# Optimization experiments

Hardware: AMD Instinct MI355X
Metric: run time of the kernel (lower is better)

The kernel has to match this reference:

```python
"""Hybrid parallel-branch decoder block (Griffin-style gated merge) with two causal token mixers.

Each layer does the following.
  xn = RMSNorm(x)
  One combined input projection of xn is split column-wise into: the MLA query latent, the MLA KV latent,
  the MLA decoupled rotary key, the differential-attention q/k/v, and the two branch gate pre-activations.
  Branch A is multi-head latent attention (DeepSeek-V3 style): low-rank q / kv latents, each RMSNormed and
  up-projected, plus a decoupled rotary key shared by all heads.
  Branch B is differential attention: (softmax(q1 k1^T) - lambda * softmax(q2 k2^T)) V, followed by a per-head
  RMSNorm and a (1 - lambda_init) scale. Partial rotary is applied to the first quarter of each head dim.
  Each branch is projected to D_MODEL, gated by sigmoid(xn W_g + b) per channel, summed, then passed through
  one output projection and added to the residual.
  A pre-RMSNorm dense SwiGLU FFN follows with a residual add.
After the last layer a final RMSNorm is applied.

Inputs: x (BATCH, SEQ, D_MODEL) float32; positions (BATCH, SEQ) int32; per-layer weights stacked on a
leading DEPTH axis. Output: (BATCH, SEQ, D_MODEL).
"""
import math
import jax, jax.numpy as jnp
from jax import lax
import numpy as np

D_MODEL = 1024
BATCH = 2
SEQ = 8192
DEPTH = 1

ROPE_THETA = 500000.0
NORM_EPS = 1e-6
BLOCK_Q = 128
MLA_HEADS = 8
MLA_NOPE_DIM = 64
MLA_ROPE_DIM = 32
MLA_QK_DIM = MLA_NOPE_DIM + MLA_ROPE_DIM
MLA_V_DIM = 64
MLA_Q_RANK = 384
MLA_KV_RANK = 256
MLA_WIDTH = MLA_HEADS * MLA_V_DIM
DIFF_HEADS = 4
DIFF_HEAD_DIM = 64
DIFF_V_DIM = 2 * DIFF_HEAD_DIM
DIFF_ROT_DIM = DIFF_HEAD_DIM // 4
DIFF_QK_WIDTH = DIFF_HEADS * 2 * DIFF_HEAD_DIM
DIFF_WIDTH = DIFF_HEADS * DIFF_V_DIM
N_BRANCHES = 2
IN_SIZES = (MLA_Q_RANK, MLA_KV_RANK, MLA_ROPE_DIM, DIFF_QK_WIDTH, DIFF_QK_WIDTH, DIFF_WIDTH, N_BRANCHES * D_MODEL)
IN_WIDTH = MLA_Q_RANK + MLA_KV_RANK + MLA_ROPE_DIM + 2 * DIFF_QK_WIDTH + DIFF_WIDTH + N_BRANCHES * D_MODEL
FFN_HIDDEN = ((-(-8 * D_MODEL // 3) + 255) // 256) * 256


def rmsnorm(x, g):
    xf = x.astype(jnp.float32)
    y = xf * lax.rsqrt(jnp.mean(xf * xf, axis=-1, keepdims=True) + NORM_EPS)
    return (y * g.astype(jnp.float32)).astype(x.dtype)


def apply_rope(x, positions, rot_dim):
    """Rotate-half rotary on the first rot_dim dims of x [B, S, ..., D]; positions [B, S]."""
    half = rot_dim // 2
    inv_freq = jnp.exp(-math.log(ROPE_THETA) * jnp.arange(half, dtype=jnp.float32) * (2.0 / rot_dim))
    ang = positions.astype(jnp.float32)[..., None] * inv_freq
    ang = ang.reshape(ang.shape[:2] + (1,) * (x.ndim - 3) + (half,))
    cos, sin = jnp.cos(ang), jnp.sin(ang)
    xr = x[..., :rot_dim].astype(jnp.float32)
    x1, x2 = xr[..., :half], xr[..., half:]
    rot = jnp.concatenate([x1 * cos - x2 * sin, x2 * cos + x1 * sin], axis=-1).astype(x.dtype)
    return jnp.concatenate([rot, x[..., rot_dim:]], axis=-1)


def causal_attention(q, k, v):
    """Causal softmax attention swept over 128-query blocks. q,k [B,S,H,Dk], v [B,S,H,Dv] -> [B,S,H,Dv]."""
    B, S, H, Dk = q.shape
    Dv = v.shape[-1]
    nb = S // BLOCK_Q
    scale = Dk ** -0.5
    qb = q.reshape(B, nb, BLOCK_Q, H, Dk).transpose(1, 0, 2, 3, 4)
    kpos = jnp.arange(S)

    def one_block(args):
        qi, i = args
        s = jnp.einsum('bqhd,bkhd->bhqk', qi, k).astype(jnp.float32) * scale
        qpos = i * BLOCK_Q + jnp.arange(BLOCK_Q)
        s = jnp.where(kpos[None, :] <= qpos[:, None], s, -jnp.inf)
        p = jax.nn.softmax(s, axis=-1).astype(v.dtype)
        return jnp.einsum('bhqk,bkhd->bqhd', p, v)

    out = lax.map(one_block, (qb, jnp.arange(nb)))
    return out.transpose(1, 0, 2, 3, 4).reshape(B, S, H, Dv)


def setup_inputs(seed: int = 0) -> dict:
    key = jax.random.key(seed)
    ks = jax.random.split(key, 24)

    def dense(k, fan_in, fan_out):
        return jax.random.normal(k, (DEPTH, fan_in, fan_out), jnp.float32) * fan_in ** -0.5

    def gain(k, n):
        return 1.0 + 0.02 * jax.random.normal(k, (DEPTH, n), jnp.float32)

    def small(k, n, s):
        return s * jax.random.normal(k, (DEPTH, n), jnp.float32)

    x = jax.random.normal(ks[0], (BATCH, SEQ, D_MODEL), jnp.float32)
    positions = jnp.broadcast_to(jnp.arange(SEQ, dtype=jnp.int32)[None, :], (BATCH, SEQ))
    return {
        "x": x,
        "positions": positions,
        "norm_mix_g": gain(ks[1], D_MODEL),
        "w_in": dense(ks[2], D_MODEL, IN_WIDTH),
        "b_gate": small(ks[3], N_BRANCHES * D_MODEL, 0.1),
        "mla_q_norm_g": gain(ks[4], MLA_Q_RANK),
        "mla_w_uq": dense(ks[5], MLA_Q_RANK, MLA_HEADS * MLA_QK_DIM),
        "mla_kv_norm_g": gain(ks[6], MLA_KV_RANK),
        "mla_w_ukv": dense(ks[7], MLA_KV_RANK, MLA_HEADS * (MLA_NOPE_DIM + MLA_V_DIM)),
        "diff_lambda_q1": small(ks[8], DIFF_HEAD_DIM, 0.1),
        "diff_lambda_k1": small(ks[9], DIFF_HEAD_DIM, 0.1),
        "diff_lambda_q2": small(ks[10], DIFF_HEAD_DIM, 0.1),
        "diff_lambda_k2": small(ks[11], DIFF_HEAD_DIM, 0.1),
        "diff_subln_g": gain(ks[12], DIFF_V_DIM),
        "w_branch_mla": dense(ks[13], MLA_WIDTH, D_MODEL),
        "w_branch_diff": dense(ks[14], DIFF_WIDTH, D_MODEL),
        "w_out": dense(ks[15], D_MODEL, D_MODEL),
        "norm_ffn_g": gain(ks[16], D_MODEL),
        "w_ffn_gate": dense(ks[17], D_MODEL, FFN_HIDDEN),
        "w_ffn_up": dense(ks[18], D_MODEL, FFN_HIDDEN),
        "w_ffn_down": dense(ks[19], FFN_HIDDEN, D_MODEL),
        "norm_final_g": 1.0 + 0.02 * jax.random.normal(ks[20], (D_MODEL,), jnp.float32),
    }


def reference(x, positions, norm_mix_g, w_in, b_gate, mla_q_norm_g, mla_w_uq, mla_kv_norm_g, mla_w_ukv,
              diff_lambda_q1, diff_lambda_k1, diff_lambda_q2, diff_lambda_k2, diff_subln_g,
              w_branch_mla, w_branch_diff, w_out, norm_ffn_g, w_ffn_gate, w_ffn_up, w_ffn_down, norm_final_g):
    B, S, _ = x.shape
    split_idx = [int(v) for v in np.cumsum(IN_SIZES)[:-1]]
    for l in range(DEPTH):
        xn = rmsnorm(x, norm_mix_g[l])
        proj = jnp.einsum('bsd,de->bse', xn, w_in[l])
        q_lat, kv_lat, k_rope, dq, dk, dv, gate_pre = jnp.split(proj, split_idx, axis=-1)

        q = jnp.einsum('bsr,re->bse', rmsnorm(q_lat, mla_q_norm_g[l]), mla_w_uq[l])
        q = q.reshape(B, S, MLA_HEADS, MLA_QK_DIM)
        q_nope, q_pe = q[..., :MLA_NOPE_DIM], apply_rope(q[..., MLA_NOPE_DIM:], positions, MLA_ROPE_DIM)
        kv = jnp.einsum('bsr,re->bse', rmsnorm(kv_lat, mla_kv_norm_g[l]), mla_w_ukv[l])
        kv = kv.reshape(B, S, MLA_HEADS, MLA_NOPE_DIM + MLA_V_DIM)
        k_nope, v_mla = kv[..., :MLA_NOPE_DIM], kv[..., MLA_NOPE_DIM:]
        k_pe = apply_rope(k_rope[:, :, None, :], positions, MLA_ROPE_DIM)
        q_mla = jnp.concatenate([q_nope, q_pe], axis=-1)
        k_mla = jnp.concatenate([k_nope, jnp.broadcast_to(k_pe, (B, S, MLA_HEADS, MLA_ROPE_DIM))], axis=-1)
        o_mla = causal_attention(q_mla, k_mla, v_mla).reshape(B, S, MLA_WIDTH)

        dq = apply_rope(dq.reshape(B, S, DIFF_HEADS, 2, DIFF_HEAD_DIM), positions, DIFF_ROT_DIM)
        dk = apply_rope(dk.reshape(B, S, DIFF_HEADS, 2, DIFF_HEAD_DIM), positions, DIFF_ROT_DIM)
        dv = dv.reshape(B, S, DIFF_HEADS, DIFF_V_DIM)
        o1 = causal_attention(dq[..., 0, :], dk[..., 0, :], dv)
        o2 = causal_attention(dq[..., 1, :], dk[..., 1, :], dv)
        lambda_init = 0.8 - 0.6 * math.exp(-0.3 * l)
        lam = (jnp.exp(jnp.sum(diff_lambda_q1[l].astype(jnp.float32) * diff_lambda_k1[l].astype(jnp.float32)))
               - jnp.exp(jnp.sum(diff_lambda_q2[l].astype(jnp.float32) * diff_lambda_k2[l].astype(jnp.float32)))
               + lambda_init).astype(o1.dtype)
        o_diff = rmsnorm(o1 - lam * o2, diff_subln_g[l]) * (1.0 - lambda_init)
        o_diff = o_diff.reshape(B, S, DIFF_WIDTH)

        gates = jax.nn.sigmoid(gate_pre + b_gate[l])
        g_mla, g_diff = gates[..., :D_MODEL], gates[..., D_MODEL:]
        merged = (g_mla * jnp.einsum('bse,ed->bsd', o_mla, w_branch_mla[l])
                  + g_diff * jnp.einsum('bse,ed->bsd', o_diff, w_branch_diff[l]))
        x = x + jnp.einsum('bsd,de->bse', merged, w_out[l])

        hn = rmsnorm(x, norm_ffn_g[l])
        hid = jax.nn.silu(jnp.einsum('bsd,df->bsf', hn, w_ffn_gate[l])) * jnp.einsum('bsd,df->bsf', hn, w_ffn_up[l])
        x = x + jnp.einsum('bsf,fd->bsd', hid, w_ffn_down[l])
    return rmsnorm(x, norm_final_g)
```

## Files before the change

kernel.hip:

```cpp
#include <hip/hip_runtime.h>
#include <hip/hip_cooperative_groups.h>
#include <cstdio>
#include <cstdint>
namespace cg = cooperative_groups;
namespace pg8 {
#define PG8_LAS __attribute__((address_space(3)))
typedef unsigned short bf16_t;
typedef short bf16x8 __attribute__((ext_vector_type(8)));
typedef float f32x4 __attribute__((ext_vector_type(4)));
typedef unsigned u32x4 __attribute__((ext_vector_type(4)));
constexpr int BM = 256, BK = 64, HALF = 128, HTB = HALF * BK * 2  , STAGE_BYTES = 8 * HTB, NXCD = 8, WGM = 8;

__host__ __device__ __forceinline__ int lds_byte(int r, int c) { const int st = (r >> 4) * 2 + (c >> 5), rr = r & 15, cc = c & 31, ob = rr * 64 + cc * 2; return st * 1024 + (ob ^ (((ob >> 9) & 1) << 5)); }
__host__ __device__ __forceinline__ void stage_rc(int b, int& R, int& C) { const int st = b / 1024, sb = b % 1024, swz = sb ^ (((sb >> 9) & 1) << 5); R = (st >> 1) * 16 + swz / 64; C = (st & 1) * 32 + (swz % 64) / 2; }
__host__ __device__ __forceinline__ int perm32(int rho) { const int n = rho >> 4, i = rho & 15; return 8 * (i >> 2) + 4 * n + (i & 3); }

struct Unit { int pm, pn; };
struct Gemm { const bf16_t* A; const bf16_t* Bt; int M, N, K; };

struct StaticOrder {
    int nM, nN, nwg, G, c;
    __host__ __device__ void init(int M, int N, int G_, int c_) { nM = M / BM; nN = N / BM; nwg = nM * nN; G = G_; c = c_; }
    __host__ __device__ bool next(int i, Unit& u) const {
        const long L = (long)i * G + c; if (L >= nwg) return false;
// ... 273 lines not shown
                            const f32x4 c0 = *(const f32x4*)(tmc + (size_t)row * 16 + 8 * (fq & 1)), c1 = *(const f32x4*)(tmc + (size_t)row * 16 + 8 * (fq & 1) + 4);
                            const f32x4 s0 = *(const f32x4*)(tms + (size_t)row * 16 + 8 * (fq & 1)), s1 = *(const f32x4*)(tms + (size_t)row * 16 + 8 * (fq & 1) + 4);
                            f32x4 v0 = acc[ai][bj][m][0], v1 = acc[ai][bj][m][1];
#pragma unroll
                            for (int j = 0; j < 4; ++j) {
                                const float p0 = __shfl_xor(v0[j], 32), p1 = __shfl_xor(v1[j], 32);
                                if (fq < 2) { v0[j] = v0[j] * c0[j] - p0 * s0[j]; v1[j] = v1[j] * c1[j] - p1 * s1[j]; }
                                else { v0[j] = v0[j] * c0[j] + p0 * s0[j]; v1[j] = v1[j] * c1[j] + p1 * s1[j]; }
                            }
                            const v4u w = pack8(v0, v1);
#pragma unroll
                            for (int h = 0; h < 8; ++h) *(v4u*)(Km + (size_t)row * 768 + h * 96 + 64 + 8 * fq) = w;
                        }
                }
            }
        }
    }
};
struct EpiQup {
    static constexpr bool PERM = false, AFTER_DRAIN = false;
    bf16* Qm; const float *ssq, *tmc, *tms;
    __device__ __forceinline__ void operator()(const f32x4 (&acc)[2][2][4][2], const Unit& u, int wr, int wc, int fr, int fq) const {
        const int row0 = u.pm * 256 + wr * 64 + fr;
#pragma unroll
        for (int ai = 0; ai < 2; ++ai)
#pragma unroll
            for (int m = 0; m < 4; ++m) {
                const int row = row0 + ai * 128 + m * 16;
                const f32x4 pa = *(const f32x4*)(ssq + (size_t)row * 16), pb = *(const f32x4*)(ssq + (size_t)row * 16 + 4), pc = *(const f32x4*)(ssq + (size_t)row * 16 + 8);
                const float sq = ((pa[0] + pa[1]) + (pa[2] + pa[3])) + ((pb[0] + pb[1]) + (pb[2] + pb[3])) + ((pc[0] + pc[1]) + (pc[2] + pc[3]));
                const float rs = rsqrtf(sq * (1.f / 384.f) + EPS) * QS_M;
#pragma unroll
                for (int bj = 0; bj < 2; ++bj) {
                    const int gi = 8 * u.pn + 4 * bj + wc, part = gi % 3;
                    f32x4 v0 = acc[ai][bj][m][0] * rs, v1 = acc[ai][bj][m][1] * rs;
                    if (part == 2) {
                        const f32x4 c = *(const f32x4*)(tmc + (size_t)row * 16 + 4 * fq), s = *(const f32x4*)(tms + (size_t)row * 16 + 4 * fq);
                        const f32x4 o0 = v0 * c - v1 * s, o1 = v1 * c + v0 * s; v0 = o0; v1 = o1;
                    }
                    bf16* p = Qm + (size_t)row * 768 + 32 * gi + 4 * fq;
                    *(v2u*)p = pack4(v0); *(v2u*)(p + 16) = pack4(v1);
                }
                asm volatile("" ::: "memory");
            }
    }
};
struct EpiKVup {
    static constexpr bool PERM = false, AFTER_DRAIN = false;
    bf16 *Km, *VmT; const float* sskv;
    __device__ __forceinline__ void operator()(const f32x4 (&acc)[2][2][4][2], const Unit& u, int wr, int wc, int fr, int fq) const {
        const int row0 = u.pm * 256 + wr * 64 + fr;
#pragma unroll
        for (int ai = 0; ai < 2; ++ai)
#pragma unroll
            for (int m = 0; m < 4; ++m) {
                const int row = row0 + ai * 128 + m * 16; const int b = row >> 13, pos = row & (SEQ - 1), pp = (pos & ~15) | p16(pos & 15);
                const f32x4 pa = *(const f32x4*)(sskv + (size_t)row * 8), pb = *(const f32x4*)(sskv + (size_t)row * 8 + 4);
                const float rs = rsqrtf((((pa[0] + pa[1]) + (pa[2] + pa[3])) + ((pb[0] + pb[1]) + (pb[2] + pb[3]))) * (1.f / 256.f) + EPS);
#pragma unroll
                for (int bj = 0; bj < 2; ++bj) {
                    const int head = 2 * u.pn + bj;
                    const f32x4 v0 = acc[ai][bj][m][0] * rs, v1 = acc[ai][bj][m][1] * rs;
                    if (wc < 2) {
                        bf16* p = Km + (size_t)row * 768 + head * 96 + 32 * wc + 4 * fq;
                        *(v2u*)p = pack4(v0); *(v2u*)(p + 16) = pack4(v1);
                    } else {
                        bf16* base = VmT + ((size_t)((b * 8 + head) * 64 + 32 * (wc - 2) + 4 * fq)) * SEQ + pp;
#pragma unroll
                        for (int j = 0; j < 4; ++j) { base[(size_t)j * SEQ] = (bf16)f2bf(v0[j]); base[(size_t)(16 + j) * SEQ] = (bf16)f2bf(v1[j]); }
                    }
                }
                asm volatile("" ::: "memory");
            }
    }
};
template <int STEP> struct EpiBranch {
    static constexpr bool PERM = false, AFTER_DRAIN = false;
    const bf16* GATES; float* TMP; bf16* MERGED;
    __device__ __forceinline__ void operator()(const f32x4 (&acc)[2][2][4][2], const Unit& u, int wr, int wc, int fr, int fq) const {
        const int row0 = u.pm * 256 + wr * 64 + fr, col0 = u.pn * 256 + wc * 32 + 4 * fq;
#pragma unroll
        for (int ai = 0; ai < 2; ++ai)
#pragma unroll
            for (int m = 0; m < 4; ++m) {
                const int row = row0 + ai * 128 + m * 16;
#pragma unroll
                for (int bj = 0; bj < 2; ++bj)
#pragma unroll
                    for (int n = 0; n < 2; ++n) {
                        const int col = col0 + bj * 128 + n * 16;
                        const v2u gw = *(const v2u*)(GATES + (size_t)row * 2048 + STEP * 1024 + col);
                        const f32x4 g = {bf2f(gw.x & 0xffffu), bf2f(gw.x >> 16), bf2f(gw.y & 0xffffu), bf2f(gw.y >> 16)};
                        float* tp = TMP + (size_t)row * 1024 + col;
                        if (STEP == 0) *(f32x4*)tp = acc[ai][bj][m][n] * g;
                        else { const f32x4 t = *(const f32x4*)tp; *(v2u*)(MERGED + (size_t)row * 1024 + col) = pack4(t + acc[ai][bj][m][n] * g); }
                    }
            }
    }
};
struct EpiRes {
    static constexpr bool PERM = false, AFTER_DRAIN = false;
    const float* base; float* out; bf16* outb; float* ss;
    __device__ __forceinline__ void operator()(const f32x4 (&acc)[2][2][4][2], const Unit& u, int wr, int wc, int fr, int fq) const {
        const int row0 = u.pm * 256 + wr * 64 + fr, col0 = u.pn * 256 + wc * 32 + 4 * fq;
#pragma unroll
        for (int ai = 0; ai < 2; ++ai)
#pragma unroll
            for (int m = 0; m < 4; ++m) {
                const int row = row0 + ai * 128 + m * 16; float s = 0.f;
#pragma unroll
                for (int bj = 0; bj < 2; ++bj)
#pragma unroll
                    for (int n = 0; n < 2; ++n) {
                        const size_t off = (size_t)row * 1024 + col0 + bj * 128 + n * 16;
                        const f32x4 v = *(const f32x4*)(base + off) + acc[ai][bj][m][n];
                        s += (v[0] * v[0] + v[1] * v[1]) + (v[2] * v[2] + v[3] * v[3]);
                        *(f32x4*)(out + off) = v;
                        if (outb) *(v2u*)(outb + off) = pack4(v);
                    }
                s += __shfl_xor(s, 16); s += __shfl_xor(s, 32);
                if (fq == 0) ss[(size_t)row * 16 + u.pn * 4 + wc] = s;
            }
    }
};
struct EpiSwiglu {
    static constexpr bool PERM = true, AFTER_DRAIN = false;
    bf16* H; const float* ss1;
    __device__ __forceinline__ void operator()(const f32x4 (&acc)[2][2][4][2], const Unit& u, int wr, int wc, int fr, int fq) const {
        const int row0 = u.pm * 256 + wr * 64 + fr, col0 = u.pn * 128 + wc * 32 + 8 * fq;
#pragma unroll
        for (int ai = 0; ai < 2; ++ai)
#pragma unroll
            for (int m = 0; m < 4; ++m) {
                const int row = row0 + ai * 128 + m * 16;
                float sq = 0.f;
#pragma unroll
                for (int k = 0; k < 4; ++k) { const f32x4 p = *(const f32x4*)(ss1 + (size_t)row * 16 + 4 * k); sq += (p[0] + p[1]) + (p[2] + p[3]); }
                const float rs = rsqrtf(sq * (1.f / 1024.f) + EPS);
                f32x4 o[2];
#pragma unroll
                for (int n = 0; n < 2; ++n) {
                    const f32x4 g = acc[ai][0][m][n] * rs, up = acc[ai][1][m][n] * rs;
#pragma unroll
                    for (int j = 0; j < 4; ++j) o[n][j] = g[j] * sigmoidf_(g[j]) * up[j];
                }
                *(v4u*)(H + (size_t)row * FF + col0) = pack8(o[0], o[1]);
            }
    }
};

template <int DK, int DV>
__device__ __forceinline__ void attn_unit(LAS unsigned char* lds, const bf16* Qp, int ldq, const bf16* Kp, int ldk, const bf16* VTp, bf16* Op, int ldo, int qb) {
    constexpr int KC = DK / 8, KP = DK * 2 + 16, VP = 144, KTB = 64 * KP, BUF = KTB + DV * VP;
    constexpr int KCH = 64 * KC, VCH = DV * 8, NKL = (KCH + 511) / 512, NVL = VCH / 512, NDB = DV / 32;
    const int tid = threadIdx.x, lane = tid & 63, w = __builtin_amdgcn_readfirstlane(tid >> 6), q = lane & 31, hi = lane >> 5;
    const int q0 = qb * 256, NT = 4 * (qb + 1);
    bf16x8 qf[DK / 16];
    { const bf16* qrow = Qp + (size_t)(q0 + 32 * w + q) * ldq + 8 * hi;
#pragma unroll
      for (int c = 0; c < DK / 16; ++c) qf[c] = *(const bf16x8*)(qrow + 16 * c); }
    v4u kreg[NKL], vreg[NVL];
#define ATT_LOAD(t) do { \
    _Pragma("unroll") for (int i_ = 0; i_ < NKL; ++i_) { const int id_ = tid + 512 * i_; if ((KCH % 512 == 0) || id_ < KCH) { const int r_ = id_ / KC, c_ = id_ % KC; kreg[i_] = *(const v4u*)(Kp + (size_t)(64 * (t) + r_) * ldk + c_ * 8); } } \
    _Pragma("unroll") for (int i_ = 0; i_ < NVL; ++i_) { const int id_ = tid + 512 * i_; const int d_ = id_ >> 3, c_ = id_ & 7; vreg[i_] = *(const v4u*)(VTp + (size_t)d_ * SEQ + 64 * (t) + c_ * 8); } } while (0)
#define ATT_STORE(buf) do { \
    _Pragma("unroll") for (int i_ = 0; i_ < NKL; ++i_) { const int id_ = tid + 512 * i_; if ((KCH % 512 == 0) || id_ < KCH) { const int r_ = id_ / KC, c_ = id_ % KC; *(LAS v4u*)(lds + (buf) * BUF + r_ * KP + c_ * 16) = kreg[i_]; } } \
    _Pragma("unroll") for (int i_ = 0; i_ < NVL; ++i_) { const int id_ = tid + 512 * i_; const int d_ = id_ >> 3, c_ = id_ & 7; *(LAS v4u*)(lds + (buf) * BUF + KTB + d_ * VP + c_ * 16) = vreg[i_]; } } while (0)
    ATT_LOAD(0); ATT_STORE(0);
    __syncthreads();
    float mrun = -1e30f, lrun = 0.f;
    f32x16 o[NDB];
#pragma unroll
    for (int db = 0; db < NDB; ++db)
#pragma unroll
        for (int r = 0; r < 16; ++r) o[db][r] = 0.f;
    for (int t = 0; t < NT; ++t) {
        const int buf = t & 1;
        if (t + 1 < NT) ATT_LOAD(t + 1);
        const int tb = t - (NT - 4);
        if (tb < 0 || 64 * tb <= 32 * w + 31) {
            const LAS unsigned char* kb_ = lds + buf * BUF + q * KP + hi * 16;
            f32x16 s0, s1;
#pragma unroll
            for (int r = 0; r < 16; ++r) { s0[r] = 0.f; s1[r] = 0.f; }
#pragma unroll
            for (int c = 0; c < DK / 16; ++c) {
                const bf16x8 a0 = *(const LAS bf16x8*)(kb_ + c * 32), a1 = *(const LAS bf16x8*)(kb_ + 32 * KP + c * 32);
                s0 = __builtin_amdgcn_mfma_f32_32x32x16_bf16(a0, qf[c], s0, 0, 0, 0);
                s1 = __builtin_amdgcn_mfma_f32_32x32x16_bf16(a1, qf[c], s1, 0, 0, 0);
            }
            if (tb >= 0) {
                const int qrel = 32 * w + q, kb0 = 64 * tb + 4 * hi;
#pragma unroll
                for (int r = 0; r < 16; ++r) { const int kv = kb0 + (r & 3) + 8 * (r >> 2); if (kv > qrel) s0[r] = -INFINITY; if (kv + 32 > qrel) s1[r] = -INFINITY; }
            }
            float mx = fmaxf(s0[0], s1[0]);
#pragma unroll
            for (int r = 1; r < 16; ++r) mx = fmaxf(mx, fmaxf(s0[r], s1[r]));
            mx = fmaxf(mx, __shfl_xor(mx, 32));
            const float mn = fmaxf(mrun, mx), alpha = __builtin_amdgcn_exp2f(mrun - mn); mrun = mn;
            float ps = 0.f;
#pragma unroll
            for (int r = 0; r < 16; ++r) { s0[r] = __builtin_amdgcn_exp2f(s0[r] - mn); s1[r] = __builtin_amdgcn_exp2f(s1[r] - mn); ps += s0[r] + s1[r]; }
            lrun = lrun * alpha + ps;
#pragma unroll
            for (int db = 0; db < NDB; ++db)
#pragma unroll
                for (int r = 0; r < 16; ++r) o[db][r] *= alpha;
            const LAS unsigned char* vb_ = lds + buf * BUF + KTB + q * VP + hi * 16;
#pragma unroll
            for (int c4 = 0; c4 < 4; ++c4) {
                v4u pw; const int b8 = 8 * (c4 & 1);
                if (c4 < 2) { pw.x = cvt_pk_bf16(s0[b8 + 0], s0[b8 + 1]); pw.y = cvt_pk_bf16(s0[b8 + 2], s0[b8 + 3]); pw.z = cvt_pk_bf16(s0[b8 + 4], s0[b8 + 5]); pw.w = cvt_pk_bf16(s0[b8 + 6], s0[b8 + 7]); }
                else        { pw.x = cvt_pk_bf16(s1[b8 + 0], s1[b8 + 1]); pw.y = cvt_pk_bf16(s1[b8 + 2], s1[b8 + 3]); pw.z = cvt_pk_bf16(s1[b8 + 4], s1[b8 + 5]); pw.w = cvt_pk_bf16(s1[b8 + 6], s1[b8 + 7]); }
                const bf16x8 pb = __builtin_bit_cast(bf16x8, pw);
#pragma unroll
                for (int db = 0; db < NDB; ++db) {
                    const bf16x8 va = *(const LAS bf16x8*)(vb_ + db * 32 * VP + c4 * 32);
                    o[db] = __builtin_amdgcn_mfma_f32_32x32x16_bf16(va, pb, o[db], 0, 0, 0);
                }
            }
        }
        if (t + 1 < NT) ATT_STORE(buf ^ 1);
        __syncthreads();
    }
#undef ATT_LOAD
#undef ATT_STORE
    lrun += __shfl_xor(lrun, 32);
    const float inv = 1.f / lrun;
    bf16* orow = Op + (size_t)(q0 + 32 * w + q) * ldo + 4 * hi;
#pragma unroll
    for (int db = 0; db < NDB; ++db)
#pragma unroll
        for (int g = 0; g < 4; ++g) {
            const f32x4 v = {o[db][4 * g] * inv, o[db][4 * g + 1] * inv, o[db][4 * g + 2] * inv, o[db][4 * g + 3] * inv};
            *(v2u*)(orow + 32 * db + 8 * g) = pack4(v);
        }
}

__device__ __forceinline__ void tr_item(const float* W, int Nsrc, int src0, const float* g, bf16* WT, int Kdim, int dst_row0, int k0, LAS float* scr, int lane) {
#pragma unroll 8
    for (int i = 0; i < 32; ++i) { const int kk = 2 * i + (lane >> 5); float v = 0.f; if (src0 >= 0) { v = W[(size_t)(k0 + kk) * Nsrc + src0 + (lane & 31)]; if (g) v *= g[k0 + kk]; } scr[kk * 33 + (lane & 31)] = v; }
    LDS_WAIT(); asm volatile("" ::: "memory");
    const int c = lane & 7;
#pragma unroll
    for (int j = 0; j < 4; ++j) { const int n = (lane >> 3) + 8 * j; const LAS float* s = scr + (8 * c) * 33 + n;
        v4u o; o.x = pk2(s[0 * 33], s[1 * 33]); o.y = pk2(s[2 * 33], s[3 * 33]); o.z = pk2(s[4 * 33], s[5 * 33]); o.w = pk2(s[6 * 33], s[7 * 33]);
        *(v4u*)(WT + (size_t)(dst_row0 + n) * Kdim + k0 + 8 * c) = o; }
    LDS_WAIT(); asm volatile("" ::: "memory");
}
__device__ __forceinline__ int inproj_src(int pc) {
    if (pc < 512) return 672 + pc;
    if (pc < 1024) return 1184 + (pc - 512);
    if (pc < 1536) return 1696 + (pc - 1024);
    if (pc < 3584) return 2208 + (pc - 1536);
    if (pc < 3968) return pc - 3584;
    if (pc < 4224) return 384 + (pc - 3968);
    if (pc < 4256) return 640 + (pc - 4224);
    return -1;
}

typedef unsigned v4u_xb __attribute__((ext_vector_type(4)));
#define XB_TMO      128
#define XB_XCNT(j)  (256  + 64 * (j))
#define XB_XSUB(j)  (1280 + 64 * (j))
#define XB_XGEN(j)  (2304 + 64 * (j))
#define XB_TOP      3328
#define XB_TOPGEN   3392
#define XCD_BAR_WORDS 3456
#define XB_SPIN_CAP (1u << 18)

__device__ __forceinline__ unsigned xb_ld(unsigned* p)              { return __hip_atomic_load(p, __ATOMIC_RELAXED, __HIP_MEMORY_SCOPE_AGENT); }
__device__ __forceinline__ unsigned xb_add(unsigned* p, unsigned v) { return __hip_atomic_fetch_add(p, v, __ATOMIC_RELAXED, __HIP_MEMORY_SCOPE_AGENT); }
__device__ __forceinline__ unsigned xb_xcc_id() { return (unsigned)__builtin_amdgcn_s_getreg((3 << 11) | 20) & 0xFu; }
#define XB_SPIN(cond, bar) do { unsigned _sp = 0; while (cond) { __builtin_amdgcn_s_sleep(1); \
    if ((++_sp & 255u) == 0u) { if (xb_ld(&(bar)[XB_TMO])) break; if (_sp > XB_SPIN_CAP) { atomicAdd(&(bar)[XB_TMO], 1u); break; } } } } while (0)

struct XcdBarrier {
    unsigned* bar; unsigned x;
    volatile LAS unsigned* st;
};

__device__ __forceinline__ XcdBarrier xcd_barrier_post(unsigned* bar, volatile LAS unsigned* st) {
    XcdBarrier b; b.bar = bar; b.x = xb_xcc_id(); b.st = st;
    if (threadIdx.x == 0) (void)xb_add(&bar[XB_XCNT(b.x)], 1u);
    return b;
}
__device__ __forceinline__ void xcd_barrier_complete(unsigned* bar, unsigned x, unsigned& nloc, unsigned& nx) {
    const unsigned G = gridDim.x * gridDim.y * gridDim.z;
    unsigned sum, cnt, mine, sp = 0u;
    for (;;) {
        sum = 0u; cnt = 0u; mine = 0u;
#pragma unroll
        for (unsigned j = 0; j < 16; ++j) { const unsigned c = xb_ld(&bar[XB_XCNT(j)]); sum += c; cnt += (c > 0u) ? 1u : 0u; mine = (j == x) ? c : mine; }
        if (sum == G) break;
        __builtin_amdgcn_s_sleep(1);
        if ((++sp & 255u) == 0u) { if (xb_ld(&bar[XB_TMO])) break; if (sp > XB_SPIN_CAP) { atomicAdd(&bar[XB_TMO], 1u); break; } }
    }
    nloc = mine > 0u ? mine : 1u; nx = cnt > 0u ? cnt : 1u;
}

__device__ __forceinline__ void xcd_barrier(const XcdBarrier& b) {
    asm volatile("s_waitcnt vmcnt(0)" ::: "memory");
    __syncthreads();
    if (threadIdx.x == 0) {
        unsigned* bar = b.bar;
        __builtin_amdgcn_s_waitcnt(0);
        unsigned nloc = b.st[0], nx = b.st[1];
        if (nloc == 0u) { xcd_barrier_complete(bar, b.x, nloc, nx); b.st[0] = nloc; b.st[1] = nx; }
        const unsigned old = xb_add(&bar[XB_XSUB(b.x)], 1u);
        const unsigned gen = old / nloc;
        if (old + 1u == (gen + 1u) * nloc) {
            __builtin_amdgcn_fence(__ATOMIC_RELEASE, "agent");
            asm volatile("s_waitcnt vmcnt(0)" ::: "memory");
            const unsigned og = xb_add(&bar[XB_TOP], 1u);
            const unsigned tg = og / nx;
            if (og + 1u == (tg + 1u) * nx) xb_add(&bar[XB_TOPGEN], 1u);
            else XB_SPIN(xb_ld(&bar[XB_TOPGEN]) == tg, bar);
            __builtin_amdgcn_fence(__ATOMIC_ACQUIRE, "agent");
            xb_add(&bar[XB_XGEN(b.x)], 1u);
            asm volatile("s_waitcnt vmcnt(0)" ::: "memory");
        } else {
            XB_SPIN(xb_ld(&bar[XB_XGEN(b.x)]) == gen, bar);
            __builtin_amdgcn_fence(__ATOMIC_ACQUIRE, "agent");
            asm volatile("s_waitcnt vmcnt(0)" ::: "memory");
        }
    }
    __syncthreads();
}

#define GRID_SYNC() xcd_barrier(xbar)
struct Args {
    const float* x; const int* positions; const float *norm_mix_g, *w_in, *b_gate, *mla_q_norm_g, *mla_w_uq, *mla_kv_norm_g, *mla_w_ukv;
    const float *lq1, *lk1, *lq2, *lk2, *subln_g, *w_branch_mla, *w_branch_diff, *w_out, *norm_ffn_g, *w_ffn_gate, *w_ffn_up, *w_ffn_down, *norm_final_g;
    float* out; unsigned char* ws;
};

__global__ void __launch_bounds__(512, 2) fwd_megakernel(Args a) {
    extern __shared__ __attribute__((aligned(16))) unsigned char lds_raw[];
    LAS unsigned char* lds = (LAS unsigned char*)lds_raw;
    cg::grid_group grid = cg::this_grid();
    const int tid = threadIdx.x, lane = tid & 63, wave = __builtin_amdgcn_readfirstlane(tid >> 6);
    const int G = gridDim.x, bx = blockIdx.x;
    const int vcu = (G % 8 == 0) ? (bx % 8) * (G / 8) + bx / 8 : bx;
    const int gw = vcu * 8 + wave, NGW = G * 8;
    unsigned char* ws = a.ws;
    for (int u_ = tid; u_ < 64; u_ += 512) ((LAS unsigned*)(lds + 131072))[u_] = 0u;
    __syncthreads();
    grid.sync();
    XcdBarrier xbar = xcd_barrier_post((unsigned*)(ws + WS_SS) + 4096, (volatile LAS unsigned*)(lds + 131072 + 32));
    float* ssq = (float*)(ws + WS_PART); float* sskv = ssq + (size_t)M * 16; float* ss1 = sskv + (size_t)M * 16; float* ss2 = ss1 + (size_t)M * 16;
    float* tdc = (float*)(ws + WS_TAB); float* tds = tdc + (size_t)M * 8; float* tmc = tds + (size_t)M * 8; float* tms = tmc + (size_t)M * 16;
    bf16 *W1 = (bf16*)(ws + WS_W1), *W2A = (bf16*)(ws + WS_W2A), *W2B = (bf16*)(ws + WS_W2B), *W3A = (bf16*)(ws + WS_W3A), *W3B = (bf16*)(ws + WS_W3B), *W4 = (bf16*)(ws + WS_W4), *W5 = (bf16*)(ws + WS_W5), *W6 = (bf16*)(ws + WS_W6);
    bf16 *XN = (bf16*)(ws + WS_XN), *QL = (bf16*)(ws + WS_QL), *KVL = (bf16*)(ws + WS_KVL), *OM = (bf16*)(ws + WS_OM), *ODR = (bf16*)(ws + WS_ODR);
    bf16 *QD = (bf16*)(ws + WS_QD), *ODN = (bf16*)(ws + WS_ODN), *KD = (bf16*)(ws + WS_KD), *VDT = (bf16*)(ws + WS_VDT), *MERGED = (bf16*)(ws + WS_MERGED);
    bf16 *QM = (bf16*)(ws + WS_QM), *KM = (bf16*)(ws + WS_KM), *VMT = (bf16*)(ws + WS_VMT), *X1B = (bf16*)(ws + WS_X1B), *HB = (bf16*)(ws + WS_H);
    float* TMP = (float*)(ws + WS_TMP);
    bf16* GATES = (bf16*)a.out;

    if (PH(0)) {
        LAS float* scr = (LAS float*)(lds + wave * 16384);
        constexpr int I1 = 16 * (N1 / 32), I2A = 6 * 24, I2B = 4 * 32, I3 = 8 * 32, I4 = 16 * 32, I5 = 16 * (2 * FF / 32), I6 = (FF / 64) * 32;
        constexpr int NITEMS = I1 + I2A + I2B + 2 * I3 + I4 + I5 + I6;
        for (int it = gw; it < NITEMS; it += NGW) {
            int r = it;
            if (r < I1) { const int nb = r % (N1 / 32), kb = r / (N1 / 32); tr_item(a.w_in, 4256, inproj_src(32 * nb), nullptr, W1, 1024, 32 * nb, 64 * kb, scr, lane); continue; } r -= I1;
            if (r < I2A) { const int nb = r % 24, kb = r / 24; tr_item(a.mla_w_uq, 768, 32 * nb, a.mla_q_norm_g, W2A, 384, 32 * nb, 64 * kb, scr, lane); continue; } r -= I2A;
            if (r < I2B) { const int nb = r % 32, kb = r / 32; tr_item(a.mla_w_ukv, 1024, 32 * nb, a.mla_kv_norm_g, W2B, 256, 32 * nb, 64 * kb, scr, lane); continue; } r -= I2B;
            if (r < I3) { const int nb = r % 32, kb = r / 32; tr_item(a.w_branch_mla, 1024, 32 * nb, nullptr, W3A, 512, 32 * nb, 64 * kb, scr, lane); continue; } r -= I3;
            if (r < I3) { const int nb = r % 32, kb = r / 32; tr_item(a.w_branch_diff, 1024, 32 * nb, nullptr, W3B, 512, 32 * nb, 64 * kb, scr, lane); continue; } r -= I3;
            if (r < I4) { const int nb = r % 32, kb = r / 32; tr_item(a.w_out, 1024, 32 * nb, nullptr, W4, 1024, 32 * nb, 64 * kb, scr, lane); continue; } r -= I4;
            if (r < I5) { const int nb = r % (2 * FF / 32), kb = r / (2 * FF / 32); const int pc = 32 * nb, tile = pc >> 8, inner = pc & 255;
                const float* W = inner < 128 ? a.w_ffn_gate : a.w_ffn_up; tr_item(W, FF, 128 * tile + (inner & 127), a.norm_ffn_g, W5, 1024, pc, 64 * kb, scr, lane); continue; } r -= I5;
            { const int nb = r % 32, kb = r / 32; tr_item(a.w_ffn_down, 1024, 32 * nb, nullptr, W6, FF, 32 * nb, 64 * kb, scr, lane); }
        }
        for (int m = gw; m < M; m += NGW) {
            const f32x4* xr = (const f32x4*)(a.x + (size_t)m * D) + lane; const f32x4* gr = (const f32x4*)a.norm_mix_g + lane;
            f32x4 v[4]; float s = 0.f;
#pragma unroll
            for (int j = 0; j < 4; ++j) { v[j] = xr[64 * j]; s += (v[j][0] * v[j][0] + v[j][1] * v[j][1]) + (v[j][2] * v[j][2] + v[j][3] * v[j][3]); }
            const float rs = rsqrtf(wave_sum(s) * (1.f / D) + EPS);
            v2u* o8 = (v2u*)(XN + (size_t)m * D) + lane;
#pragma unroll
            for (int j = 0; j < 4; ++j) o8[64 * j] = pack4(v[j] * rs * gr[64 * j]);
        }
        const int gt = vcu * 512 + tid, NGT = G * 512;
        for (int i = gt; i < M * 24; i += NGT) {
            const int tok = i / 24, f = i % 24; const float pos = (float)a.positions[tok];
            const bool dm = f >= 8; const int fi = dm ? f - 8 : f;
            const float inv = expf((-13.122363377404328f * (float)fi) * (dm ? (2.0f / 32.0f) : (2.0f / 16.0f)));
            const float ang = pos * inv;
            const double ad = (double)ang, kd = rint(ad * 0.15915494309189535), rd = ad - kd * 6.283185307179586;
            const float rr = (float)rd, cs = __cosf(rr), sn = __sinf(rr);
            if (dm) { tmc[(size_t)tok * 16 + fi] = cs; tms[(size_t)tok * 16 + fi] = sn; } else { tdc[(size_t)tok * 8 + fi] = cs; tds[(size_t)tok * 8 + fi] = sn; }
        }
    }
    GRID_SYNC();

    if (PH(1)) {
        pg8::Gemm g{XN, W1, M, N1, D}; pg8::StaticOrder S; S.init(M, N1, G, bx);
        EpiInProj E{QD, KD, VDT, GATES, QL, KVL, KM, a.b_gate, tdc, tds, tmc, tms, ssq, sskv};
        pg8::gemm_phase<EpiInProj, pg8::StaticOrder, true, true>(lds, g, S, E);
    }
    GRID_SYNC();

    if (PH(2)) {
        pg8::Gemm g{KVL, W2B, M, 1024, 256}; pg8::StaticOrder S; S.init(M, 1024, G, bx);
        EpiKVup E{KM, VMT, sskv};
        pg8::gemm_phase<EpiKVup, pg8::StaticOrder, true, true>(lds, g, S, E);
    }
    __syncthreads();
    if (PH(3)) {
        pg8::Gemm g{QL, W2A, M, 768, 384}; pg8::StaticOrder S; S.init(M, 768, G, bx);
        EpiQup E{QM, ssq, tmc, tms};
        pg8::gemm_phase<EpiQup, pg8::StaticOrder, true, true>(lds, g, S, E);
    }
    GRID_SYNC();

    if (PH(4)) for (int j = vcu; j < 1024; j += G) {
        const int i = j >> 8, v = j & 255, bh = v >> 4, s = v & 15;
        if (i < 2) {
            const int b = bh >> 3, h = bh & 7, qb = (i == 0) ? s : 31 - s;
            attn_unit<96, 64>(lds, QM + (size_t)b * SEQ * 768 + h * 96, 768, KM + (size_t)b * SEQ * 768 + h * 96, 768, VMT + (size_t)(b * 8 + h) * 64 * SEQ, OM + (size_t)b * SEQ * 512 + h * 64, 512, qb);
        } else {
            const int b = bh >> 3, h = (bh >> 1) & 3, c = bh & 1, qb = (i == 2) ? 15 - s : 16 + s;
            attn_unit<64, 128>(lds, QD + (size_t)b * SEQ * 512 + (h * 2 + c) * 64, 512, KD + (size_t)b * SEQ * 512 + (h * 2 + c) * 64, 512, VDT + (size_t)(b * 4 + h) * 128 * SEQ, ODR + (size_t)b * SEQ * 1024 + (h * 2 + c) * 128, 1024, qb);
        }
    }
    GRID_SYNC();

    if (PH(5)) {
        pg8::Gemm g{OM, W3A, M, D, 512}; pg8::StaticOrder S; S.init(M, D, G, bx);
        EpiBranch<0> E{GATES, TMP, MERGED};
        pg8::gemm_phase<EpiBranch<0>, pg8::StaticOrder, true, true>(lds, g, S, E);
    }
    if (PH(6)) {
        const float d1 = wave_sum(a.lq1[lane] * a.lk1[lane]), d2 = wave_sum(a.lq2[lane] * a.lk2[lane]);
        const float lam = expf(d1) - expf(d2) + LAMBDA_INIT;
        f32x4 g0 = *(const f32x4*)(a.subln_g + 8 * (lane & 15)), g1 = *(const f32x4*)(a.subln_g + 8 * (lane & 15) + 4);
        g0 = g0 * (1.f - LAMBDA_INIT); g1 = g1 * (1.f - LAMBDA_INIT);
        for (int m = gw; m < M; m += NGW) {
            const int h = lane >> 4, dd = 8 * (lane & 15);
            const v4u w1 = *(const v4u*)(ODR + (size_t)m * 1024 + h * 256 + dd), w2 = *(const v4u*)(ODR + (size_t)m * 1024 + h * 256 + 128 + dd);
            float v[8];
#pragma unroll
            for (int k = 0; k < 4; ++k) { v[2 * k] = bf2f(w1[k] & 0xffffu) - lam * bf2f(w2[k] & 0xffffu); v[2 * k + 1] = bf2f(w1[k] >> 16) - lam * bf2f(w2[k] >> 16); }
            float s = 0.f;
#pragma unroll
            for (int k = 0; k < 8; ++k) s += v[k] * v[k];
            s += __shfl_xor(s, 1); s += __shfl_xor(s, 2); s += __shfl_xor(s, 4); s += __shfl_xor(s, 8);
            const float rs = rsqrtf(s * (1.f / 128.f) + EPS);
            const f32x4 o0 = {v[0] * rs * g0[0], v[1] * rs * g0[1], v[2] * rs * g0[2], v[3] * rs * g0[3]}, o1 = {v[4] * rs * g1[0], v[5] * rs * g1[1], v[6] * rs * g1[2], v[7] * rs * g1[3]};
            *(v4u*)(ODN + (size_t)m * 512 + h * 128 + dd) = pack8(o0, o1);
        }
    }
    GRID_SYNC();

    if (PH(7)) {
        pg8::Gemm g{ODN, W3B, M, D, 512}; pg8::StaticOrder S; S.init(M, D, G, bx);
        EpiBranch<1> E{GATES, TMP, MERGED};
        pg8::gemm_phase<EpiBranch<1>, pg8::StaticOrder, true, true>(lds, g, S, E);
    }
    GRID_SYNC();

    if (PH(8)) {
        pg8::Gemm g{MERGED, W4, M, D, D}; pg8::StaticOrder S; S.init(M, D, G, bx);
        EpiRes E{a.x, a.out, X1B, ss1};
        pg8::gemm_phase<EpiRes, pg8::StaticOrder, true, true>(lds, g, S, E);
    }
    GRID_SYNC();

    if (PH(9)) {
        pg8::Gemm g{X1B, W5, M, 2 * FF, D}; pg8::StaticOrder S; S.init(M, 2 * FF, G, bx);
        EpiSwiglu E{HB, ss1};
        pg8::gemm_phase<EpiSwiglu, pg8::StaticOrder, true, true>(lds, g, S, E);
    }
    GRID_SYNC();

    if (PH(10)) {
        pg8::Gemm g{HB, W6, M, D, FF}; pg8::StaticOrder S; S.init(M, D, G, bx);
        EpiRes E{a.out, a.out, nullptr, ss2};
        pg8::gemm_phase<EpiRes, pg8::StaticOrder, true, true>(lds, g, S, E);
    }
    GRID_SYNC();

    if (PH(11)) for (int m = gw; m < M; m += NGW) {
        f32x4* xr = (f32x4*)(a.out + (size_t)m * D) + lane; const f32x4* gr = (const f32x4*)a.norm_final_g + lane;
        float sq = ss2[(size_t)m * 16 + (lane & 15)];
        sq += __shfl_xor(sq, 1); sq += __shfl_xor(sq, 2); sq += __shfl_xor(sq, 4); sq += __shfl_xor(sq, 8);
        const float rs = rsqrtf(sq * (1.f / D) + EPS);
#pragma unroll
        for (int j = 0; j < 4; ++j) xr[64 * j] = xr[64 * j] * rs * gr[64 * j];
    }
}

extern "C" void kernel_launch(void* const* d_in, const int* in_sizes, int n_in, void* d_out, int out_size, void* d_ws, size_t ws_size, hipStream_t stream) {
    static int grid = 0;
    if (grid == 0) {
        if (n_in != 22 || in_sizes[0] != M * D || out_size != M * D || ws_size < WS_END) { fprintf(stderr, "kernel_launch: unexpected shapes (n_in %d, ws %zu)\n", n_in, ws_size); grid = -1; return; }
        int dev = 0, cus = 0, per_cu = 0;
        hipGetDevice(&dev); hipDeviceGetAttribute(&cus, hipDeviceAttributeMultiprocessorCount, dev);
        hipFuncSetAttribute((const void*)fwd_megakernel, hipFuncAttributeMaxDynamicSharedMemorySize, LDS_BYTES);
        hipOccupancyMaxActiveBlocksPerMultiprocessor(&per_cu, (const void*)fwd_megakernel, 512, LDS_BYTES);
        if (per_cu < 1) { fprintf(stderr, "kernel_launch: occupancy query says %d blocks per CU\n", per_cu); per_cu = 1; }
        grid = cus * (per_cu > 1 ? 1 : per_cu);
        (void)hipGetLastError();
    }
    if (grid < 0) return;
    if (hipMemsetAsync(d_ws, 0, 65536, stream) != hipSuccess) { fprintf(stderr, "kernel_launch: memset failed\n"); return; }
    Args a{};
    a.x = (const float*)d_in[0]; a.positions = (const int*)d_in[1]; a.norm_mix_g = (const float*)d_in[2]; a.w_in = (const float*)d_in[3]; a.b_gate = (const float*)d_in[4];
    a.mla_q_norm_g = (const float*)d_in[5]; a.mla_w_uq = (const float*)d_in[6]; a.mla_kv_norm_g = (const float*)d_in[7]; a.mla_w_ukv = (const float*)d_in[8];
    a.lq1 = (const float*)d_in[9]; a.lk1 = (const float*)d_in[10]; a.lq2 = (const float*)d_in[11]; a.lk2 = (const float*)d_in[12]; a.subln_g = (const float*)d_in[13];
    a.w_branch_mla = (const float*)d_in[14]; a.w_branch_diff = (const float*)d_in[15]; a.w_out = (const float*)d_in[16]; a.norm_ffn_g = (const float*)d_in[17];
    a.w_ffn_gate = (const float*)d_in[18]; a.w_ffn_up = (const float*)d_in[19]; a.w_ffn_down = (const float*)d_in[20]; a.norm_final_g = (const float*)d_in[21];
    a.out = (float*)d_out; a.ws = (unsigned char*)d_ws;
    void* args[] = {&a};
    hipError_t e = hipLaunchCooperativeKernel((const void*)fwd_megakernel, dim3(grid), dim3(512), args, LDS_BYTES, stream);
    if (e != hipSuccess) fprintf(stderr, "cooperative launch failed: %s (grid %d)\n", hipGetErrorString(e), grid);
}
```

Baseline: 1.332 ms.

## Triple-buffer attention K/V tiles and overlap next QK^T with current PV

Reworks the attention inner loop to use three LDS buffers with two register sets, prefetching tiles several steps ahead. The next tile's QK^T MFMA is issued alongside the current tile's PV product. Wave groups are staggered by one barrier so softmax work in one group overlaps MMA in the other. Q is staged in LDS instead of registers, the output rescale is skipped when the running max does not grow, and the dispatch loop is split per attention type. This adds LDS footprint, and the barrier protocol is complex with some risk of races.

```diff
diff --git a/kernel.hip b/kernel.hip
--- a/kernel.hip
+++ b/kernel.hip
@@ -449,21 +449,70 @@
 template <int DK, int DV>
 __device__ __forceinline__ void attn_unit(LAS unsigned char* lds, const bf16* Qp, int ldq, const bf16* Kp, int ldk, const bf16* VTp, bf16* Op, int ldo, int qb) {
     constexpr int KC = DK / 8, KP = DK * 2 + 16, VP = 144, KTB = 64 * KP, BUF = KTB + DV * VP;
-    constexpr int KCH = 64 * KC, VCH = DV * 8, NKL = (KCH + 511) / 512, NVL = VCH / 512, NDB = DV / 32;
+    constexpr int KCH = 64 * KC, VCH = DV * 8, NKL = (KCH + 511) / 512, NVL = VCH / 512, NDB = DV / 32, NQC = DK / 16;
     const int tid = threadIdx.x, lane = tid & 63, w = __builtin_amdgcn_readfirstlane(tid >> 6), q = lane & 31, hi = lane >> 5;
+    const bool grpB = w >= 4;
     const int q0 = qb * 256, NT = 4 * (qb + 1);
-    bf16x8 qf[DK / 16];
+    LAS bf16x8* qsp = (LAS bf16x8*)(lds + 3 * BUF + w * (NQC * 1024)) + lane;
     { const bf16* qrow = Qp + (size_t)(q0 + 32 * w + q) * ldq + 8 * hi;
 #pragma unroll
-      for (int c = 0; c < DK / 16; ++c) qf[c] = *(const bf16x8*)(qrow + 16 * c); }
-    v4u kreg[NKL], vreg[NVL];
-#define ATT_LOAD(t) do { \
-    _Pragma("unroll") for (int i_ = 0; i_ < NKL; ++i_) { const int id_ = tid + 512 * i_; if ((KCH % 512 == 0) || id_ < KCH) { const int r_ = id_ / KC, c_ = id_ % KC; kreg[i_] = *(const v4u*)(Kp + (size_t)(64 * (t) + r_) * ldk + c_ * 8); } } \
-    _Pragma("unroll") for (int i_ = 0; i_ < NVL; ++i_) { const int id_ = tid + 512 * i_; const int d_ = id_ >> 3, c_ = id_ & 7; vreg[i_] = *(const v4u*)(VTp + (size_t)d_ * SEQ + 64 * (t) + c_ * 8); } } while (0)
-#define ATT_STORE(buf) do { \
-    _Pragma("unroll") for (int i_ = 0; i_ < NKL; ++i_) { const int id_ = tid + 512 * i_; if ((KCH % 512 == 0) || id_ < KCH) { const int r_ = id_ / KC, c_ = id_ % KC; *(LAS v4u*)(lds + (buf) * BUF + r_ * KP + c_ * 16) = kreg[i_]; } } \
-    _Pragma("unroll") for (int i_ = 0; i_ < NVL; ++i_) { const int id_ = tid + 512 * i_; const int d_ = id_ >> 3, c_ = id_ & 7; *(LAS v4u*)(lds + (buf) * BUF + KTB + d_ * VP + c_ * 16) = vreg[i_]; } } while (0)
-    ATT_LOAD(0); ATT_STORE(0);
+      for (int c = 0; c < NQC; ++c) qsp[c * 64] = *(const bf16x8*)(qrow + 16 * c); }
+    v4u kra[NKL], vra[NVL], krb[NKL], vrb[NVL];
+#define ATT_LOAD(t, KR, VR) do { \
+    _Pragma("unroll") for (int i_ = 0; i_ < NKL; ++i_) { int id_ = tid + 512 * i_; if ((KCH % 512 != 0) && id_ >= KCH) id_ -= 512; { const int r_ = id_ / KC, c_ = id_ % KC; KR[i_] = *(const v4u*)(Kp + (size_t)(64 * (t) + r_) * ldk + c_ * 8); } } \
+    _Pragma("unroll") for (int i_ = 0; i_ < NVL; ++i_) { const int id_ = tid + 512 * i_; const int d_ = id_ >> 3, c_ = id_ & 7; VR[i_] = *(const v4u*)(VTp + (size_t)d_ * SEQ + 64 * (t) + c_ * 8); } } while (0)
+#define ATT_STORE(boff, KR, VR) do { \
+    _Pragma("unroll") for (int i_ = 0; i_ < NKL; ++i_) { int id_ = tid + 512 * i_; if ((KCH % 512 != 0) && id_ >= KCH) id_ -= 512; { const int r_ = id_ / KC, c_ = id_ % KC; *(LAS v4u*)(lds + (boff) + r_ * KP + c_ * 16) = KR[i_]; } } \
+    _Pragma("unroll") for (int i_ = 0; i_ < NVL; ++i_) { const int id_ = tid + 512 * i_; const int d_ = id_ >> 3, c_ = id_ & 7; *(LAS v4u*)(lds + (boff) + KTB + d_ * VP + c_ * 16) = VR[i_]; } } while (0)
+#define ATT_QK(boff) do { \
+    const LAS unsigned char* kb_ = lds + (boff) + q * KP + hi * 16; \
+    _Pragma("unroll") for (int c = 0; c < NQC; ++c) { \
+        const bf16x8 a0 = *(const LAS bf16x8*)(kb_ + c * 32), a1 = *(const LAS bf16x8*)(kb_ + 32 * KP + c * 32), qc = qsp[c * 64]; \
+        if (c == 0) { s0 = __builtin_amdgcn_mfma_f32_32x32x16_bf16(a0, qc, zacc, 0, 0, 0); s1 = __builtin_amdgcn_mfma_f32_32x32x16_bf16(a1, qc, zacc, 0, 0, 0); } \
+        else { s0 = __builtin_amdgcn_mfma_f32_32x32x16_bf16(a0, qc, s0, 0, 0, 0); s1 = __builtin_amdgcn_mfma_f32_32x32x16_bf16(a1, qc, s1, 0, 0, 0); } } } while (0)
+#define ATT_BAR() do { asm volatile("s_waitcnt lgkmcnt(0)" ::: "memory"); __builtin_amdgcn_s_barrier(); asm volatile("" ::: "memory"); } while (0)
+#define ATT_STEP(t, KRL, VRL, KRS, VRS) do { \
+    const int t_ = (t); \
+    { const int tl_ = t_ + 3 < NT ? t_ + 3 : NT - 1; ATT_LOAD(tl_, KRL, VRL); }     \
+    const int tb = t_ - (NT - 4); \
+    const bool act = tb < 0 || 64 * tb <= 32 * w + 31, actn = (t_ + 1 < NT) && (tb + 1 < 0 || 64 * (tb + 1) <= 32 * w + 31); \
+    v4u pw[4]; \
+    if (act) { \
+        if (tb >= 0) { const int qrel = 32 * w + q, kb0 = 64 * tb + 4 * hi; \
+            _Pragma("unroll") for (int r = 0; r < 16; ++r) { const int kv = kb0 + (r & 3) + 8 * (r >> 2); if (kv > qrel) s0[r] = -INFINITY; if (kv + 32 > qrel) s1[r] = -INFINITY; } } \
+        float mxa = fmaxf(fmaxf(s0[0], s0[1]), s0[2]), mxb = fmaxf(fmaxf(s1[0], s1[1]), s1[2]); \
+        mxa = fmaxf(fmaxf(mxa, s0[3]), s0[4]); mxb = fmaxf(fmaxf(mxb, s1[3]), s1[4]); \
+        _Pragma("unroll") for (int r = 5; r < 15; r += 2) { mxa = fmaxf(fmaxf(mxa, s0[r]), s0[r + 1]); mxb = fmaxf(fmaxf(mxb, s1[r]), s1[r + 1]); } \
+        float mx = fmaxf(fmaxf(mxa, mxb), fmaxf(s0[15], s1[15])); \
+        mx = fmaxf(mx, __shfl_xor(mx, 32)); \
+        if (__any(mx > mrun)) { \
+            const float mn = fmaxf(mrun, mx), alpha = __builtin_amdgcn_exp2f(mrun - mn); mrun = mn; lrun *= alpha; \
+            _Pragma("unroll") for (int db = 0; db < NDB; ++db) _Pragma("unroll") for (int r = 0; r < 16; ++r) o[db][r] *= alpha; } \
+        s0 = s0 - mrun; s1 = s1 - mrun; \
+        _Pragma("unroll") for (int r = 0; r < 16; ++r) { s0[r] = __builtin_amdgcn_exp2f(s0[r]); s1[r] = __builtin_amdgcn_exp2f(s1[r]); } \
+        { const f32x16 sm = s0 + s1; \
+          lrun += (((sm[0] + sm[1]) + (sm[2] + sm[3])) + ((sm[4] + sm[5]) + (sm[6] + sm[7]))) + (((sm[8] + sm[9]) + (sm[10] + sm[11])) + ((sm[12] + sm[13]) + (sm[14] + sm[15]))); } \
+        _Pragma("unroll") for (int c4 = 0; c4 < 4; ++c4) { const int b8 = 8 * (c4 & 1); \
+            if (c4 < 2) { pw[c4].x = cvt_pk_bf16(s0[b8 + 0], s0[b8 + 1]); pw[c4].y = cvt_pk_bf16(s0[b8 + 2], s0[b8 + 3]); pw[c4].z = cvt_pk_bf16(s0[b8 + 4], s0[b8 + 5]); pw[c4].w = cvt_pk_bf16(s0[b8 + 6], s0[b8 + 7]); } \
+            else        { pw[c4].x = cvt_pk_bf16(s1[b8 + 0], s1[b8 + 1]); pw[c4].y = cvt_pk_bf16(s1[b8 + 2], s1[b8 + 3]); pw[c4].z = cvt_pk_bf16(s1[b8 + 4], s1[b8 + 5]); pw[c4].w = cvt_pk_bf16(s1[b8 + 6], s1[b8 + 7]); } } \
+    } \
+    ATT_BAR(); \
+    if (act) { \
+        const LAS unsigned char* vb_ = lds + bcur + KTB + q * VP + hi * 16; \
+        _Pragma("unroll") for (int c4 = 0; c4 < 4; ++c4) { \
+            const bf16x8 pb = __builtin_bit_cast(bf16x8, pw[c4]); \
+            _Pragma("unroll") for (int db = 0; db < NDB; ++db) { \
+                const bf16x8 va = *(const LAS bf16x8*)(vb_ + db * 32 * VP + c4 * 32); \
+                o[db] = __builtin_amdgcn_mfma_f32_32x32x16_bf16(va, pb, o[db], 0, 0, 0); } } \
+    } \
+    if (actn) ATT_QK(bnext); \
+    ATT_STORE(bfree, KRS, VRS); \
+    ATT_BAR(); \
+    { const int tmp_ = bcur; bcur = bnext; bnext = bfree; bfree = tmp_; } } while (0)
+
+    ATT_LOAD(0, kra, vra); ATT_LOAD(1, krb, vrb);
+    ATT_STORE(0, kra, vra); ATT_STORE(BUF, krb, vrb);
+    ATT_LOAD(2, krb, vrb);
     __syncthreads();
     float mrun = -1e30f, lrun = 0.f;
     f32x16 o[NDB];
@@ -471,58 +520,22 @@
     for (int db = 0; db < NDB; ++db)
 #pragma unroll
         for (int r = 0; r < 16; ++r) o[db][r] = 0.f;
-    for (int t = 0; t < NT; ++t) {
-        const int buf = t & 1;
-        if (t + 1 < NT) ATT_LOAD(t + 1);
-        const int tb = t - (NT - 4);
-        if (tb < 0 || 64 * tb <= 32 * w + 31) {
-            const LAS unsigned char* kb_ = lds + buf * BUF + q * KP + hi * 16;
-            f32x16 s0, s1;
-#pragma unroll
-            for (int r = 0; r < 16; ++r) { s0[r] = 0.f; s1[r] = 0.f; }
-#pragma unroll
-            for (int c = 0; c < DK / 16; ++c) {
-                const bf16x8 a0 = *(const LAS bf16x8*)(kb_ + c * 32), a1 = *(const LAS bf16x8*)(kb_ + 32 * KP + c * 32);
-                s0 = __builtin_amdgcn_mfma_f32_32x32x16_bf16(a0, qf[c], s0, 0, 0, 0);
-                s1 = __builtin_amdgcn_mfma_f32_32x32x16_bf16(a1, qf[c], s1, 0, 0, 0);
-            }
-            if (tb >= 0) {
-                const int qrel = 32 * w + q, kb0 = 64 * tb + 4 * hi;
-#pragma unroll
-                for (int r = 0; r < 16; ++r) { const int kv = kb0 + (r & 3) + 8 * (r >> 2); if (kv > qrel) s0[r] = -INFINITY; if (kv + 32 > qrel) s1[r] = -INFINITY; }
-            }
-            float mx = fmaxf(s0[0], s1[0]);
-#pragma unroll
-            for (int r = 1; r < 16; ++r) mx = fmaxf(mx, fmaxf(s0[r], s1[r]));
-            mx = fmaxf(mx, __shfl_xor(mx, 32));
-            const float mn = fmaxf(mrun, mx), alpha = __builtin_amdgcn_exp2f(mrun - mn); mrun = mn;
-            float ps = 0.f;
-#pragma unroll
-            for (int r = 0; r < 16; ++r) { s0[r] = __builtin_amdgcn_exp2f(s0[r] - mn); s1[r] = __builtin_amdgcn_exp2f(s1[r] - mn); ps += s0[r] + s1[r]; }
-            lrun = lrun * alpha + ps;
-#pragma unroll
-            for (int db = 0; db < NDB; ++db)
-#pragma unroll
-                for (int r = 0; r < 16; ++r) o[db][r] *= alpha;
-            const LAS unsigned char* vb_ = lds + buf * BUF + KTB + q * VP + hi * 16;
-#pragma unroll
-            for (int c4 = 0; c4 < 4; ++c4) {
-                v4u pw; const int b8 = 8 * (c4 & 1);
-                if (c4 < 2) { pw.x = cvt_pk_bf16(s0[b8 + 0], s0[b8 + 1]); pw.y = cvt_pk_bf16(s0[b8 + 2], s0[b8 + 3]); pw.z = cvt_pk_bf16(s0[b8 + 4], s0[b8 + 5]); pw.w = cvt_pk_bf16(s0[b8 + 6], s0[b8 + 7]); }
-                else        { pw.x = cvt_pk_bf16(s1[b8 + 0], s1[b8 + 1]); pw.y = cvt_pk_bf16(s1[b8 + 2], s1[b8 + 3]); pw.z = cvt_pk_bf16(s1[b8 + 4], s1[b8 + 5]); pw.w = cvt_pk_bf16(s1[b8 + 6], s1[b8 + 7]); }
-                const bf16x8 pb = __builtin_bit_cast(bf16x8, pw);
-#pragma unroll
-                for (int db = 0; db < NDB; ++db) {
-                    const bf16x8 va = *(const LAS bf16x8*)(vb_ + db * 32 * VP + c4 * 32);
-                    o[db] = __builtin_amdgcn_mfma_f32_32x32x16_bf16(va, pb, o[db], 0, 0, 0);
-                }
-            }
-        }
-        if (t + 1 < NT) ATT_STORE(buf ^ 1);
-        __syncthreads();
-    }
+    f32x16 s0, s1;
+    const f32x16 zacc = {0.f, 0.f, 0.f, 0.f, 0.f, 0.f, 0.f, 0.f, 0.f, 0.f, 0.f, 0.f, 0.f, 0.f, 0.f, 0.f};
+    ATT_QK(0);
+    if (grpB) ATT_BAR();
+    int bcur = 0, bnext = BUF, bfree = 2 * BUF;
+#pragma unroll 1
+    for (int t = 0; t < NT; t += 2) {
+        ATT_STEP(t, kra, vra, krb, vrb);
+        ATT_STEP(t + 1, krb, vrb, kra, vra);
+    }
+    if (!grpB) ATT_BAR();
+#undef ATT_BAR
 #undef ATT_LOAD
 #undef ATT_STORE
+#undef ATT_QK
+#undef ATT_STEP
     lrun += __shfl_xor(lrun, 32);
     const float inv = 1.f / lrun;
     bf16* orow = Op + (size_t)(q0 + 32 * w + q) * ldo + 4 * hi;
@@ -714,12 +727,16 @@
     }
     GRID_SYNC();
 
-    if (PH(4)) for (int j = vcu; j < 1024; j += G) {
-        const int i = j >> 8, v = j & 255, bh = v >> 4, s = v & 15;
-        if (i < 2) {
+    if (PH(4)) {
+#pragma unroll 1
+        for (int j = vcu; j < 512; j += G) {
+            const int i = j >> 8, v = j & 255, bh = v >> 4, s = v & 15;
             const int b = bh >> 3, h = bh & 7, qb = (i == 0) ? s : 31 - s;
             attn_unit<96, 64>(lds, QM + (size_t)b * SEQ * 768 + h * 96, 768, KM + (size_t)b * SEQ * 768 + h * 96, 768, VMT + (size_t)(b * 8 + h) * 64 * SEQ, OM + (size_t)b * SEQ * 512 + h * 64, 512, qb);
-        } else {
+        }
+#pragma unroll 1
+        for (int j = 512 + vcu; j < 1024; j += G) {
+            const int i = j >> 8, v = j & 255, bh = v >> 4, s = v & 15;
             const int b = bh >> 3, h = (bh >> 1) & 3, c = bh & 1, qb = (i == 2) ? 15 - s : 16 + s;
             attn_unit<64, 128>(lds, QD + (size_t)b * SEQ * 512 + (h * 2 + c) * 64, 512, KD + (size_t)b * SEQ * 512 + (h * 2 + c) * 64, 512, VDT + (size_t)(b * 4 + h) * 128 * SEQ, ODR + (size_t)b * SEQ * 1024 + (h * 2 + c) * 128, 1024, qb);
         }
```

Result: faster. 1.305 ms (-2.1%).
